# Optimization experiments

Hardware: AMD Instinct MI355X
Metric: run time of the kernel (lower is better)

Reference implementation:

```python
import math
import jax, jax.numpy as jnp
from jax import lax
import numpy as np

D_MODEL = 1024
BATCH = 8
SEQ = 4096
DEPTH = 4

MEM_LEN = 256
SSM_WIDTH = D_MODEL // 2
SSM_GROUP = 16
SSM_GROUPS = SSM_WIDTH // SSM_GROUP
SSM_STATE = 64
DT_MIN = 1e-3
DT_MAX = 1e-1
MLA_HEADS = 8
MLA_NOPE = 64
MLA_ROPE = 32
MLA_V = 64
MLA_Q_RANK = 256
MLA_KV_RANK = 128
MLA_WIDTH = MLA_HEADS * MLA_V
ROPE_THETA = 10000.0
Q_BLOCK = 128
X_HEADS = 4
X_HEAD_DIM = 128
X_WIDTH = X_HEADS * X_HEAD_DIM
N_BRANCH = 3
IN_WIDTHS = (SSM_WIDTH, SSM_WIDTH, MLA_Q_RANK, MLA_KV_RANK, MLA_ROPE, MLA_WIDTH, X_WIDTH, X_WIDTH, N_BRANCH * D_MODEL)
D_IN = sum(IN_WIDTHS)
ALPHA = (2 * DEPTH) ** 0.25
BETA = (8 * DEPTH) ** -0.25
NORM_EPS = 1e-5
POS_OFFSET_MAX = 1024


def _layer_norm(x, g, b):
    xf = x.astype(jnp.float32)
    mu = jnp.mean(xf, axis=-1, keepdims=True)
    var = jnp.mean(jnp.square(xf - mu), axis=-1, keepdims=True)
    y = (xf - mu) * lax.rsqrt(var + NORM_EPS) * g.astype(jnp.float32) + b.astype(jnp.float32)
    return y.astype(x.dtype)


def _rms_norm(x, g):
    xf = x.astype(jnp.float32)
    y = xf * lax.rsqrt(jnp.mean(jnp.square(xf), axis=-1, keepdims=True) + NORM_EPS) * g.astype(jnp.float32)
    return y.astype(x.dtype)


def _rope_tables(positions):
    inv_freq = ROPE_THETA ** (-jnp.arange(0, MLA_ROPE, 2, dtype=jnp.float32) / MLA_ROPE)
    ang = positions.astype(jnp.float32)[..., None] * inv_freq
    return jnp.cos(ang)[:, :, None, :], jnp.sin(ang)[:, :, None, :]


def _apply_rope(t, cos, sin):
    tf = t.astype(jnp.float32)
    t1, t2 = jnp.split(tf, 2, axis=-1)
    out = jnp.concatenate([t1 * cos - t2 * sin, t1 * sin + t2 * cos], axis=-1)
    return out.astype(t.dtype)


def _complex_scan_combine(e1, e2):
    a1r, a1i, b1r, b1i = e1
    a2r, a2i, b2r, b2i = e2
    ar = a1r * a2r - a1i * a2i
    ai = a1r * a2i + a1i * a2r
    br = a2r * b1r - a2i * b1i + b2r
    bi = a2r * b1i + a2i * b1r + b2i
    return ar, ai, br, bi


def _s5_ssm(u, a_re, a_im, log_dt, b_re, b_im, c_re, c_im, d_skip):
    bsz, s, _ = u.shape
    f32 = jnp.float32
    uf = u.astype(f32).reshape(bsz, s, SSM_GROUPS, SSM_GROUP)
    dt = jnp.exp(log_dt.astype(f32))[:, None]
    lr, li = a_re.astype(f32), a_im.astype(f32)
    mag = jnp.exp(lr * dt)
    lb_re = mag * jnp.cos(li * dt)
    lb_im = mag * jnp.sin(li * dt)
    nr, ni = lb_re - 1.0, lb_im
    den = lr * lr + li * li
    f_re = (nr * lr + ni * li) / den
    f_im = (ni * lr - nr * li) / den
    br, bi = b_re.astype(f32), b_im.astype(f32)
    bb_re = f_re[..., None] * br - f_im[..., None] * bi
    bb_im = f_re[..., None] * bi + f_im[..., None] * br
    bu_re = jnp.einsum('bsgc,gpc->bsgp', uf, bb_re)
    bu_im = jnp.einsum('bsgc,gpc->bsgp', uf, bb_im)
    a_re_t = jnp.broadcast_to(lb_re, bu_re.shape)
    a_im_t = jnp.broadcast_to(lb_im, bu_im.shape)
    _, _, h_re, h_im = lax.associative_scan(_complex_scan_combine, (a_re_t, a_im_t, bu_re, bu_im), axis=1)
    y = (jnp.einsum('bsgp,gcp->bsgc', h_re, c_re.astype(f32))
         - jnp.einsum('bsgp,gcp->bsgc', h_im, c_im.astype(f32)))
    y = y.reshape(bsz, s, SSM_WIDTH) + d_skip.astype(f32) * u.astype(f32)
    return y.astype(u.dtype)


def _s5_glu(y, w_glu, b_glu):
    g = jax.nn.gelu(y)
    a, b = jnp.split(g @ w_glu + b_glu, 2, axis=-1)
    return a * jax.nn.sigmoid(b)


def _mla_attention(c_q, c_kv, k_rope_in, q_norm, w_uq, kv_norm, w_ukv, cos, sin):
    bsz, s, _ = c_q.shape
    q = (_rms_norm(c_q, q_norm) @ w_uq).reshape(bsz, s, MLA_HEADS, MLA_NOPE + MLA_ROPE)
    q_nope = q[..., :MLA_NOPE]
    q_rope = _apply_rope(q[..., MLA_NOPE:], cos, sin)
    kv = (_rms_norm(c_kv, kv_norm) @ w_ukv).reshape(bsz, s, MLA_HEADS, MLA_NOPE + MLA_V)
    k_nope, v = kv[..., :MLA_NOPE], kv[..., MLA_NOPE:]
    k_rope = _apply_rope(k_rope_in[:, :, None, :], cos, sin)[:, :, 0, :]
    scale = (MLA_NOPE + MLA_ROPE) ** -0.5
    neg = jnp.finfo(jnp.float32).min
    outs = []
    for blk in range(s // Q_BLOCK):
        q0 = blk * Q_BLOCK
        kend = q0 + Q_BLOCK
        sc = (jnp.einsum('bqhd,bkhd->bhqk', q_nope[:, q0:kend], k_nope[:, :kend])
              + jnp.einsum('bqhr,bkr->bhqk', q_rope[:, q0:kend], k_rope[:, :kend]))
        sc = sc.astype(jnp.float32) * scale
        causal = (q0 + jnp.arange(Q_BLOCK))[:, None] >= jnp.arange(kend)[None, :]
        p = jax.nn.softmax(jnp.where(causal, sc, neg), axis=-1)
        outs.append(jnp.einsum('bhqk,bkhd->bqhd', p.astype(v.dtype), v[:, :kend]))
    return jnp.concatenate(outs, axis=1).reshape(bsz, s, MLA_WIDTH)


def _memory_attention(q_in, mem, w_mem_kv):
    bsz, s, _ = q_in.shape
    m = mem.shape[1]
    kv = (mem @ w_mem_kv).reshape(bsz, m, 2, X_HEADS, X_HEAD_DIM)
    k, v = kv[:, :, 0], kv[:, :, 1]
    q = q_in.reshape(bsz, s, X_HEADS, X_HEAD_DIM)
    sc = jnp.einsum('bshd,bmhd->bhsm', q, k).astype(jnp.float32) * X_HEAD_DIM ** -0.5
    p = jax.nn.softmax(sc, axis=-1)
    return jnp.einsum('bhsm,bmhd->bshd', p.astype(v.dtype), v).reshape(bsz, s, X_WIDTH)


def setup_inputs(seed: int = 0) -> dict:
    key = jax.random.key(seed)
    ks = jax.random.split(key, 26)
    f32 = jnp.float32

    def nrm(k, shape, scale):
        return scale * jax.random.normal(k, shape, f32)

    x = nrm(ks[0], (BATCH, SEQ, D_MODEL), 1.0)
    mem = nrm(ks[1], (BATCH, MEM_LEN, D_MODEL), 1.0)
    offsets = jax.random.randint(ks[2], (BATCH, 1), 0, POS_OFFSET_MAX, dtype=jnp.int32)
    positions = offsets + jnp.arange(SEQ, dtype=jnp.int32)[None, :]
    w_in = nrm(ks[3], (DEPTH, D_MODEL, D_IN), D_MODEL ** -0.5)
    b_gate = nrm(ks[4], (DEPTH, N_BRANCH * D_MODEL), 0.01)
    ssm_a_re = -0.5 + nrm(ks[5], (DEPTH, SSM_GROUPS, SSM_STATE), 0.01)
    ssm_a_im = math.pi * jnp.arange(SSM_STATE, dtype=f32) + nrm(ks[6], (DEPTH, SSM_GROUPS, SSM_STATE), 0.01)
    ssm_log_dt = jax.random.uniform(ks[7], (DEPTH, SSM_GROUPS), f32, math.log(DT_MIN), math.log(DT_MAX))
    ssm_b_re = nrm(ks[8], (DEPTH, SSM_GROUPS, SSM_STATE, SSM_GROUP), (2 * SSM_GROUP) ** -0.5)
    ssm_b_im = nrm(ks[9], (DEPTH, SSM_GROUPS, SSM_STATE, SSM_GROUP), (2 * SSM_GROUP) ** -0.5)
    ssm_c_re = nrm(ks[10], (DEPTH, SSM_GROUPS, SSM_GROUP, SSM_STATE), (2 * SSM_STATE) ** -0.5)
    ssm_c_im = nrm(ks[11], (DEPTH, SSM_GROUPS, SSM_GROUP, SSM_STATE), (2 * SSM_STATE) ** -0.5)
    ssm_d = nrm(ks[12], (DEPTH, SSM_WIDTH), 1.0)
    w_glu = nrm(ks[13], (DEPTH, SSM_WIDTH, 2 * SSM_WIDTH), SSM_WIDTH ** -0.5)
    b_glu = nrm(ks[14], (DEPTH, 2 * SSM_WIDTH), 0.01)
    mla_q_norm = 1.0 + nrm(ks[15], (DEPTH, MLA_Q_RANK), 0.01)
    w_uq = nrm(ks[16], (DEPTH, MLA_Q_RANK, MLA_HEADS * (MLA_NOPE + MLA_ROPE)), MLA_Q_RANK ** -0.5)
    mla_kv_norm = 1.0 + nrm(ks[17], (DEPTH, MLA_KV_RANK), 0.01)
    w_ukv = nrm(ks[18], (DEPTH, MLA_KV_RANK, MLA_HEADS * (MLA_NOPE + MLA_V)), MLA_KV_RANK ** -0.5)
    w_mem_kv = nrm(ks[19], (DEPTH, D_MODEL, 2 * X_WIDTH), D_MODEL ** -0.5)
    p_ssm = nrm(ks[20], (DEPTH, SSM_WIDTH, D_MODEL), BETA * SSM_WIDTH ** -0.5)
    p_mla = nrm(ks[21], (DEPTH, MLA_WIDTH, D_MODEL), BETA * MLA_WIDTH ** -0.5)
    p_mem = nrm(ks[22], (DEPTH, X_WIDTH, D_MODEL), BETA * X_WIDTH ** -0.5)
    w_out = nrm(ks[23], (DEPTH, D_MODEL, D_MODEL), BETA * D_MODEL ** -0.5)
    ln_g = 1.0 + nrm(ks[24], (DEPTH, D_MODEL), 0.01)
    ln_b = nrm(ks[25], (DEPTH, D_MODEL), 0.01)
    return {'x': x, 'mem': mem, 'positions': positions, 'w_in': w_in, 'b_gate': b_gate,
            'ssm_a_re': ssm_a_re, 'ssm_a_im': ssm_a_im, 'ssm_log_dt': ssm_log_dt,
            'ssm_b_re': ssm_b_re, 'ssm_b_im': ssm_b_im, 'ssm_c_re': ssm_c_re, 'ssm_c_im': ssm_c_im,
            'ssm_d': ssm_d, 'w_glu': w_glu, 'b_glu': b_glu,
            'mla_q_norm': mla_q_norm, 'w_uq': w_uq, 'mla_kv_norm': mla_kv_norm, 'w_ukv': w_ukv,
            'w_mem_kv': w_mem_kv, 'p_ssm': p_ssm, 'p_mla': p_mla, 'p_mem': p_mem,
            'w_out': w_out, 'ln_g': ln_g, 'ln_b': ln_b}


def reference(x, mem, positions, w_in, b_gate, ssm_a_re, ssm_a_im, ssm_log_dt, ssm_b_re, ssm_b_im,
              ssm_c_re, ssm_c_im, ssm_d, w_glu, b_glu, mla_q_norm, w_uq, mla_kv_norm, w_ukv,
              w_mem_kv, p_ssm, p_mla, p_mem, w_out, ln_g, ln_b):
    bsz, s, d = x.shape
    cos, sin = _rope_tables(positions)
    split_points = np.cumsum(IN_WIDTHS)[:-1].tolist()
    for l in range(DEPTH):
        proj = x @ w_in[l]
        u, z_ssm, c_q, c_kv, k_rope, z_mla, q_mem, z_mem, gate_logits = jnp.split(proj, split_points, axis=-1)
        gates = jax.nn.sigmoid((gate_logits + b_gate[l]).astype(jnp.float32)).astype(x.dtype)
        gates = gates.reshape(bsz, s, N_BRANCH, d)
        y_ssm = _s5_ssm(u, ssm_a_re[l], ssm_a_im[l], ssm_log_dt[l], ssm_b_re[l], ssm_b_im[l],
                        ssm_c_re[l], ssm_c_im[l], ssm_d[l])
        y_ssm = _s5_glu(y_ssm, w_glu[l], b_glu[l]) * jax.nn.silu(z_ssm)
        y_mla = _mla_attention(c_q, c_kv, k_rope, mla_q_norm[l], w_uq[l], mla_kv_norm[l], w_ukv[l], cos, sin)
        y_mla = y_mla * jax.nn.silu(z_mla)
        y_mem = _memory_attention(q_mem, mem, w_mem_kv[l]) * jax.nn.silu(z_mem)
        merged = (gates[:, :, 0] * (y_ssm @ p_ssm[l])
                  + gates[:, :, 1] * (y_mla @ p_mla[l])
                  + gates[:, :, 2] * (y_mem @ p_mem[l]))
        x = _layer_norm(ALPHA * x + merged @ w_out[l], ln_g[l], ln_b[l])
    return x
```

## Files before the change

### kernel.hip

```cpp
#include <hip/hip_runtime.h>
#include <hip/hip_cooperative_groups.h>
#include <cstdio>
#include <cstdint>
namespace cg = cooperative_groups;

#ifndef MK_MULTI
#define MK_MULTI 0
#endif

#ifndef PROBE_JOB
#define PROBE_JOB 0
#endif
#ifndef K1MASK
#define K1MASK 15
#endif
#ifndef PHMASK
#define PHMASK 255
#endif
#define LAS __attribute__((address_space(3)))
typedef unsigned short bf16_t;
typedef short bf16x8 __attribute__((ext_vector_type(8)));
typedef float f32x2 __attribute__((ext_vector_type(2)));
typedef float f32x4 __attribute__((ext_vector_type(4)));
typedef float f32x16 __attribute__((ext_vector_type(16)));
// ... 289 lines not shown
#pragma unroll
        for (int n = 0; n < 2; ++n) { ba[n] = *(const f32x4*)(bglu + j0 + 4 * n); bb[n] = *(const f32x4*)(bglu + 512 + j0 + 4 * n); }
#pragma unroll
        for (int ai = 0; ai < 2; ++ai)
#pragma unroll
            for (int m = 0; m < 4; ++m) { bf16_t* p = PA + (size_t)EPI_ROW(u, ai, m) * PAW + C_ZS + j0; const u32x4 z = *(const u32x4*)p; float y[8];
#pragma unroll
                for (int n = 0; n < 2; ++n) { const f32x4 a = acc[ai][0][m][n] + ba[n], b = acc[ai][1][m][n] + bb[n];
#pragma unroll
                    for (int e = 0; e < 4; ++e) y[4 * n + e] = a[e] * sigmoidf_(b[e]); }
                u32x4 w; w.x = cvtpk(y[0] * bflo(z.x), y[1] * bfhi(z.x)); w.y = cvtpk(y[2] * bflo(z.y), y[3] * bfhi(z.y)); w.z = cvtpk(y[4] * bflo(z.z), y[5] * bfhi(z.z)); w.w = cvtpk(y[6] * bflo(z.w), y[7] * bfhi(z.w));
                *(u32x4*)p = w; asm volatile("" ::: "memory"); }
    }
};
struct EpiMerge {
    bf16_t* G; bf16_t* O; int ldo;
    __device__ __forceinline__ bool keep(const Unit& u) const { return u.sub < 2; }
    __device__ __forceinline__ void operator()(Acc& acc, const Unit& u, int wr, int wc, int fr, int fq) const {
        const int sub = u.sub;
#pragma unroll
        for (int ai = 0; ai < 2; ++ai)
#pragma unroll
            for (int m = 0; m < 4; ++m) { bf16_t* rowp = G + (size_t)EPI_ROW(u, ai, m) * PAW + EPI_COL(u, 0);
#pragma unroll
                for (int bj = 0; bj < 2; ++bj) { const u32x4 ga = *(const u32x4*)(rowp + bj * 128 + sub * 1024);
                    float f[8] = {bflo(ga.x), bfhi(ga.x), bflo(ga.y), bfhi(ga.y), bflo(ga.z), bfhi(ga.z), bflo(ga.w), bfhi(ga.w)};
                    if (sub < 2) { const u32x4 gb = *(const u32x4*)(rowp + bj * 128 + (sub + 1) * 1024);
                        const float d[8] = {bflo(gb.x), bfhi(gb.x), bflo(gb.y), bfhi(gb.y), bflo(gb.z), bfhi(gb.z), bflo(gb.w), bfhi(gb.w)};
#pragma unroll
                        for (int e = 0; e < 8; ++e) f[e] = f[e] / fmaxf(d[e], 1e-30f); }
                    f32x4 v0 = acc[ai][bj][m][0], v1 = acc[ai][bj][m][1];
#pragma unroll
                    for (int e = 0; e < 4; ++e) { v0[e] *= f[e]; v1[e] *= f[4 + e]; }
                    acc[ai][bj][m][0] = v0; acc[ai][bj][m][1] = v1;
                    if (sub == 2) { u32x4 w; w.x = cvtpk(v0[0], v0[1]); w.y = cvtpk(v0[2], v0[3]); w.z = cvtpk(v1[0], v1[1]); w.w = cvtpk(v1[2], v1[3]); *(u32x4*)(O + (size_t)EPI_ROW(u, ai, m) * ldo + EPI_COL(u, bj)) = w; } } }
    }
};
struct MergeOrder {
    int G, c; const char* PA; const char* WP;
    __device__ bool next(int i, Unit& u) const {
        const int tile = (i / 3) * G + c; if (tile >= 512) return false;
        u.sub = i % 3; u.pm = tile >> 2; u.pn = tile & 3;
        const int colA = (u.sub == 0) ? C_ZS : (u.sub == 1) ? C_ZM : C_ZX;
        u.a = PA + ((size_t)u.pm * 256 * PAW + colA) * 2; u.b = WP + (size_t)u.sub * (1024 * 512 * 2) + (size_t)u.pn * (256 * 512 * 2); return true;
    }
};
struct EpiOut {
    const float* xres; float* out;
    __device__ __forceinline__ bool keep(const Unit&) const { return false; }
    __device__ __forceinline__ void operator()(Acc& acc, const Unit& u, int wr, int wc, int fr, int fq) const {
#pragma unroll
        for (int ai = 0; ai < 2; ++ai)
#pragma unroll
            for (int m = 0; m < 4; ++m) { const size_t off = (size_t)EPI_ROW(u, ai, m) * DM + EPI_COL(u, 0);
#pragma unroll
                for (int bj = 0; bj < 2; ++bj)
#pragma unroll
                    for (int n = 0; n < 2; ++n) { const f32x4 x = *(const f32x4*)(xres + off + bj * 128 + 4 * n); *(f32x4*)(out + off + bj * 128 + 4 * n) = x * ALPHA + acc[ai][bj][m][n]; } }
    }
};
}

#define MFMA32(a, b, c) __builtin_amdgcn_mfma_f32_32x32x16_bf16((a), (b), (c), 0, 0, 0)
template <int DQK, int DK1, int DV, bool CAUSAL>
__device__ __forceinline__ void attn_unit(LAS unsigned char* lds, const bf16_t* Q, int ldq, const bf16_t* K1, int ldk1, const bf16_t* K2, int ldk2,
                                          const bf16_t* V, int ldv, bf16_t* ZO, int ldo, int q0, int nt) {
    constexpr int KROW = (DQK + 8) * 2, VROW = 136, KBUF = 64 * KROW, VBUF = DV * VROW, BUF = KBUF + VBUF;
    constexpr int KCH = DQK / 8, VCH = DV / 8, NKL = (64 * KCH + 511) / 512, NVL = (64 * VCH) / 512, NS = DQK / 16, NDB = DV / 32;
    int tid = threadIdx.x; asm volatile("" : "+v"(tid));
    const int lane = tid & 63, r = lane & 31, h = lane >> 5, w = __builtin_amdgcn_readfirstlane(tid >> 6);
    bf16x8 qf[NS];
    { const bf16_t* qrow = Q + (size_t)(q0 + 32 * w + r) * ldq + 8 * h;
#pragma unroll
      for (int s = 0; s < NS; ++s) qf[s] = *(const bf16x8*)(qrow + 16 * s); }
    f32x16 o[NDB];
#pragma unroll
    for (int db = 0; db < NDB; ++db)
#pragma unroll
        for (int i = 0; i < 16; ++i) o[db][i] = 0.f;
    float mref = 0.f, lrun = 0.f;
    f32x16 negm;
#pragma unroll
    for (int i = 0; i < 16; ++i) negm[i] = 0.f;
    u32x4 kreg[NKL], vreg[NVL];
#define ATT_LOAD(t) do { \
    _Pragma("unroll") for (int i_ = 0; i_ < NKL; ++i_) { const int c_ = tid + 512 * i_; if (c_ < 64 * KCH) { const int row_ = c_ / KCH, col_ = 8 * (c_ % KCH); const size_t kv_ = (size_t)(64 * (t) + row_); \
        const bf16_t* src_ = (col_ < DK1) ? K1 + kv_ * ldk1 + col_ : K2 + kv_ * ldk2 + (col_ - DK1); kreg[i_] = *(const u32x4*)src_; } } \
    _Pragma("unroll") for (int i_ = 0; i_ < NVL; ++i_) { const int c_ = tid + 512 * i_; const int row_ = c_ / VCH, ch_ = c_ % VCH; vreg[i_] = *(const u32x4*)(V + (size_t)(64 * (t) + row_) * ldv + 8 * ch_); } } while (0)
#define ATT_STORE(buf) do { LAS unsigned char* kb_ = lds + (buf) * BUF; LAS unsigned char* vb_ = kb_ + KBUF; \
    _Pragma("unroll") for (int i_ = 0; i_ < NKL; ++i_) { const int c_ = tid + 512 * i_; if (c_ < 64 * KCH) { const int row_ = c_ / KCH, col_ = 8 * (c_ % KCH); *(LAS u32x4*)(kb_ + row_ * KROW + col_ * 2) = kreg[i_]; } } \
    _Pragma("unroll") for (int i_ = 0; i_ < NVL; ++i_) { const int c_ = tid + 512 * i_; const int row_ = c_ / VCH, ch_ = c_ % VCH; const u32x4 v_ = vreg[i_]; LAS unsigned char* p_ = vb_ + (8 * ch_) * VROW + row_ * 2; \
        *(LAS bf16_t*)(p_) = (bf16_t)(v_.x & 0xffff); *(LAS bf16_t*)(p_ + VROW) = (bf16_t)(v_.x >> 16); *(LAS bf16_t*)(p_ + 2 * VROW) = (bf16_t)(v_.y & 0xffff); *(LAS bf16_t*)(p_ + 3 * VROW) = (bf16_t)(v_.y >> 16); \
        *(LAS bf16_t*)(p_ + 4 * VROW) = (bf16_t)(v_.z & 0xffff); *(LAS bf16_t*)(p_ + 5 * VROW) = (bf16_t)(v_.z >> 16); *(LAS bf16_t*)(p_ + 6 * VROW) = (bf16_t)(v_.w & 0xffff); *(LAS bf16_t*)(p_ + 7 * VROW) = (bf16_t)(v_.w >> 16); } } while (0)
    ATT_LOAD(0); ATT_STORE(0); __syncthreads();
    const int qg = q0 + 32 * w + r;
    bool first = true;
    for (int t = 0; t < nt; ++t) {
        const int buf = t & 1;
        if (t + 1 < nt) ATT_LOAD(t + 1);
        const bool active = !CAUSAL || (64 * t <= q0 + 32 * w + 31);
        if (active) {
            LAS unsigned char* kb = lds + buf * BUF; LAS unsigned char* vb = kb + KBUF;
            f32x16 s0 = negm, s1 = negm;
#pragma unroll
            for (int s = 0; s < NS; ++s) { const bf16x8 k0 = *(const LAS bf16x8*)(kb + r * KROW + (16 * s + 8 * h) * 2); const bf16x8 k1 = *(const LAS bf16x8*)(kb + (32 + r) * KROW + (16 * s + 8 * h) * 2);
                s0 = MFMA32(k0, qf[s], s0); s1 = MFMA32(k1, qf[s], s1); }
            if (CAUSAL && (64 * t + 63 > q0 + 32 * w)) {
#pragma unroll
                for (int i = 0; i < 16; ++i) { const int kv = 64 * t + crow(i, h); if (kv > qg) s0[i] = -1e30f; if (kv + 32 > qg) s1[i] = -1e30f; } }
            float mx = fmaxf(fmaxf(s0[0], s1[0]), s0[1]);
#pragma unroll
            for (int i = 2; i < 16; i += 2) mx = fmaxf(fmaxf(mx, s0[i]), s0[i + 1]);
#pragma unroll
            for (int i = 1; i < 16; i += 2) mx = fmaxf(fmaxf(mx, s1[i]), s1[(i + 1) & 15]);
            mx = fmaxf(mx, __shfl_xor(mx, 32));
            if (first || __any(mx > 8.0f)) {
                const float dl = first ? mx : fmaxf(mx, 0.f); first = false; mref += dl;
                const float alpha = __builtin_amdgcn_exp2f(-dl); lrun *= alpha;
#pragma unroll
                for (int i = 0; i < 16; ++i) { s0[i] -= dl; s1[i] -= dl; negm[i] = -mref; }
#pragma unroll
                for (int db = 0; db < NDB; ++db)
#pragma unroll
                    for (int i = 0; i < 16; ++i) o[db][i] *= alpha;
            }
            float ps = 0.f;
#pragma unroll
            for (int i = 0; i < 16; ++i) { s0[i] = __builtin_amdgcn_exp2f(s0[i]); s1[i] = __builtin_amdgcn_exp2f(s1[i]); ps += s0[i] + s1[i]; }
            lrun += ps;
            bf16x8 pf[4];
#pragma unroll
            for (int s = 0; s < 2; ++s) { u32x4 a, b;
                a.x = cvtpk(s0[8 * s], s0[8 * s + 1]); a.y = cvtpk(s0[8 * s + 2], s0[8 * s + 3]); a.z = cvtpk(s0[8 * s + 4], s0[8 * s + 5]); a.w = cvtpk(s0[8 * s + 6], s0[8 * s + 7]);
                b.x = cvtpk(s1[8 * s], s1[8 * s + 1]); b.y = cvtpk(s1[8 * s + 2], s1[8 * s + 3]); b.z = cvtpk(s1[8 * s + 4], s1[8 * s + 5]); b.w = cvtpk(s1[8 * s + 6], s1[8 * s + 7]);
                pf[s] = __builtin_bit_cast(bf16x8, a); pf[2 + s] = __builtin_bit_cast(bf16x8, b); }
#pragma unroll
            for (int db = 0; db < NDB; ++db)
#pragma unroll
                for (int ks = 0; ks < 4; ++ks) {
                    const LAS unsigned char* vp = vb + (32 * db + r) * VROW + (16 * ks + 4 * h) * 2;
                    const u32x2 lo = *(const LAS u32x2*)vp, hi = *(const LAS u32x2*)(vp + 16);
                    u32x4 vv; vv.x = lo.x; vv.y = lo.y; vv.z = hi.x; vv.w = hi.y;
                    o[db] = MFMA32(__builtin_bit_cast(bf16x8, vv), pf[ks], o[db]); }
        }
        if (t + 1 < nt) ATT_STORE(buf ^ 1);
        __syncthreads();
    }
#undef ATT_LOAD
#undef ATT_STORE
    const float lt = lrun + __shfl_xor(lrun, 32), inv = 1.0f / lt;
#pragma unroll
    for (int db = 0; db < NDB; ++db)
#pragma unroll
        for (int g4 = 0; g4 < 4; ++g4) { bf16_t* zp = ZO + (size_t)qg * ldo + 32 * db + 8 * g4 + 4 * h; const u32x2 z = *(const u32x2*)zp;
            u32x2 wv; wv.x = cvtpk(o[db][4 * g4] * inv * bflo(z.x), o[db][4 * g4 + 1] * inv * bfhi(z.x)); wv.y = cvtpk(o[db][4 * g4 + 2] * inv * bflo(z.y), o[db][4 * g4 + 3] * inv * bfhi(z.y));
            *(u32x2*)zp = wv; }
}

template <bool OUT>
__device__ __forceinline__ void ssm_task(LAS unsigned char* wl, int task, bf16_t* PA, const unsigned char* tab, const float* dskip, f32x2* SS) {
    int lane = threadIdx.x & 63; asm volatile("" : "+v"(lane));
    const int r = lane & 31, h = lane >> 5, row16 = lane & 15, quad = lane >> 4;
    const int chunk = task & 7, g = (task >> 3) & 31, b = task >> 8;
    const bf16_t* BBt = (const bf16_t*)tab; const bf16_t* CMt = (const bf16_t*)(tab + 128 * 1024);
    const f32x2* LAM = (const f32x2*)(tab + 256 * 1024); const f32x2* LAML = (const f32x2*)(tab + 272 * 1024);
    bf16x8 bbf[4], cmf[4];
#pragma unroll
    for (int nb = 0; nb < 4; ++nb) bbf[nb] = *(const bf16x8*)(BBt + ((size_t)(g * 128 + 32 * nb + r)) * 16 + 8 * h);
    if (OUT) {
#pragma unroll
        for (int ks = 0; ks < 4; ++ks) cmf[ks] = *(const bf16x8*)(CMt + ((size_t)(g * 16 + row16)) * 128 + 32 * ks + 8 * quad);
    }
    const f32x2 lam = LAM[g * 64 + lane];
    const float dsk = OUT ? dskip[16 * g + row16] : 0.f;
    float hr = 0.f, hi = 0.f;
    f32x2* ssb = SS + ((size_t)(b * 32 + g) * SSM_NC) * 64 + lane;
    if (OUT) { const f32x2 lL = LAML[g * 64 + lane];
        for (int k = 0; k < chunk; ++k) { const f32x2 s = ssb[(size_t)k * 64]; const float nr = lL.x * hr - lL.y * hi + s.x, ni = lL.x * hi + lL.y * hr + s.y; hr = nr; hi = ni; } }
    LAS float* W = (LAS float*)wl;
    const size_t tokc = (size_t)b * SEQ + chunk * SSM_L;
    bf16x8 uf = *(const bf16x8*)(PA + (tokc + r) * PAW + C_U + 16 * g + 8 * h);
    for (int sub = 0; sub < SSM_L / 32; ++sub) {
        const size_t tok0 = tokc + sub * 32;
        bf16x8 ufn = uf;
        if (sub + 1 < SSM_L / 32) ufn = *(const bf16x8*)(PA + (tok0 + 32 + r) * PAW + C_U + 16 * g + 8 * h);
        bf16_t uv[2][4];
        if (OUT) {
#pragma unroll
            for (int mb = 0; mb < 2; ++mb)
#pragma unroll
                for (int j = 0; j < 4; ++j) uv[mb][j] = PA[(tok0 + 16 * mb + 4 * quad + j) * PAW + C_U + 16 * g + row16];
        }
#pragma unroll
        for (int nb = 0; nb < 4; ++nb) { f32x16 z;
#pragma unroll
            for (int i = 0; i < 16; ++i) z[i] = 0.f;
            const f32x16 bu = MFMA32(uf, bbf[nb], z);
#pragma unroll
            for (int i = 0; i < 16; ++i) W[crow(i, h) * 132 + 32 * nb + r] = bu[i]; }
        LDS_WAIT();
        f32x2 bq[32];
#pragma unroll
        for (int t = 0; t < 32; ++t) bq[t] = *(const LAS f32x2*)(W + t * 132 + 2 * lane);
        LDS_WAIT();
#pragma unroll
        for (int t = 0; t < 32; ++t) { const float nr = lam.x * hr - lam.y * hi + bq[t].x, ni = lam.x * hi + lam.y * hr + bq[t].y; hr = nr; hi = ni;
            if (OUT) *(LAS unsigned*)((LAS unsigned char*)W + t * 528 + 4 * lane) = cvtpk(hr, hi); }
        if (OUT) {
            LDS_WAIT();
#pragma unroll
            for (int mb = 0; mb < 2; ++mb) { f32x4 acc = (f32x4){0.f, 0.f, 0.f, 0.f};
#pragma unroll
                for (int ks = 0; ks < 4; ++ks) { const bf16x8 af = *(const LAS bf16x8*)((LAS unsigned char*)W + (16 * mb + row16) * 528 + (32 * ks + 8 * quad) * 2);
                    acc = __builtin_amdgcn_mfma_f32_16x16x32_bf16(af, cmf[ks], acc, 0, 0, 0); }
#pragma unroll
                for (int j = 0; j < 4; ++j) { bf16_t* p = PA + (tok0 + 16 * mb + 4 * quad + j) * PAW + C_U + 16 * g + row16; const float y = acc[j] + dsk * bf2f(uv[mb][j]); *p = f2bf(gelu_tanh(y)); } }
            LDS_WAIT();
        }
        uf = ufn;
    }
    if (!OUT) ssb[(size_t)chunk * 64] = (f32x2){hr, hi};
}

enum { MAT_PLAIN = 0, MAT_WIN = 1, MAT_WGLU = 2, MAT_WUQ = 3 };
__device__ __forceinline__ void cvt_item(const float* W, int ldw, int K, bf16_t* WT, int mat, int item, int nblk, LAS float* scr, int lane, const float* kscale) {
    const int kb = item / nblk, nb = item % nblk, k0 = 64 * kb, n0 = 32 * nb, n = n0 + (lane & 31);
    int src = n; float sc = 1.f;
    if (mat == MAT_WIN) {
        if (n < 1408) src = n; else if (n < 1440) { const int j = n - 1408; src = 1408 + ((j & 1) ? 16 + (j >> 1) : (j >> 1)); } else if (n < 1536) src = -1; else src = n - 96;
        if (n >= C_QX && n < C_ZX) sc = QMEM_SCALE;
    } else if (mat == MAT_WGLU) { const int pn = n >> 8, bj = (n >> 7) & 1, i = n & 127; src = bj * 512 + 128 * pn + i; }
    else if (mat == MAT_WUQ) { const int hd = n / 96; int d = n % 96; if (d >= 64) { const int j = d - 64; d = 64 + ((j & 1) ? 16 + (j >> 1) : (j >> 1)); } src = 96 * hd + d; sc = MLA_SCALE; }
// ... 76 lines not shown
        unsigned nloc = b.st[0], nx = b.st[1];
        if (nloc == 0u) { xcd_barrier_complete(bar, b.x, nloc, nx); b.st[0] = nloc; b.st[1] = nx; }
        const unsigned old = xb_add(&bar[XB_XSUB(b.x)], 1u);
        const unsigned gen = old / nloc;
        if (old + 1u == (gen + 1u) * nloc) {
            __builtin_amdgcn_fence(__ATOMIC_RELEASE, "agent");
            asm volatile("s_waitcnt vmcnt(0)" ::: "memory");
            const unsigned og = xb_add(&bar[XB_TOP], 1u);
            const unsigned tg = og / nx;
            if (og + 1u == (tg + 1u) * nx) xb_add(&bar[XB_TOPGEN], 1u);
            else XB_SPIN(xb_ld(&bar[XB_TOPGEN]) == tg, bar);
            __builtin_amdgcn_fence(__ATOMIC_ACQUIRE, "agent");
            xb_add(&bar[XB_XGEN(b.x)], 1u);
            asm volatile("s_waitcnt vmcnt(0)" ::: "memory");
        } else {
            XB_SPIN(xb_ld(&bar[XB_XGEN(b.x)]) == gen, bar);
            __builtin_amdgcn_fence(__ATOMIC_ACQUIRE, "agent");
            asm volatile("s_waitcnt vmcnt(0)" ::: "memory");
        }
    }
    __syncthreads();
}
constexpr int NWAVES = 8, LDS_BYTES = 147456, LDS_BARST = 147392;
constexpr size_t WS_CTL = 0, CTL_BYTES = 16384;
constexpr int N_PHASES = 1 + 7 * DEPTH;

__global__ void __launch_bounds__(NWAVES * 64, 2) mk_fwd(Args args) {
    extern __shared__ __attribute__((aligned(16))) unsigned char lds_raw[];
    LAS unsigned char* lds = (LAS unsigned char*)lds_raw;
    const int G = gridDim.x, cu = blockIdx.x, NGW = G * NWAVES;
    unsigned char* ws = args.ws;
#if !MK_MULTI
    if (threadIdx.x < 2) ((LAS unsigned*)(lds + LDS_BARST))[threadIdx.x] = 0u;
    __syncthreads();
    const XcdBarrier gbar = xcd_barrier_post((unsigned*)(ws + WS_CTL), (volatile LAS unsigned*)(lds + LDS_BARST));
#endif
    bf16_t* XB = (bf16_t*)(ws + WS_XB); bf16_t* PA = (bf16_t*)(ws + WS_PA); bf16_t* RG = (bf16_t*)(ws + WS_R);
    bf16_t* QB = (bf16_t*)(ws + WS_R + R_Q); bf16_t* KN = (bf16_t*)(ws + WS_R + R_KN); bf16_t* KR = (bf16_t*)(ws + WS_R + R_KR); bf16_t* VB = (bf16_t*)(ws + WS_R + R_V);
    bf16_t* MEMB = (bf16_t*)(ws + WS_MEMB); bf16_t* MEMKV = (bf16_t*)(ws + WS_MEMKV);
    float* SQP = (float*)(ws + WS_SQP); float* SKP = (float*)(ws + WS_SKP); float* ROPE = (float*)(ws + WS_ROPE); f32x2* SS = (f32x2*)(ws + WS_SS);
    unsigned char* wb = ws + WS_WB;
    bf16_t* DUMMY = (bf16_t*)(ws + WS_R + 120 * MiB);
    const float* xin = (const float*)args.in[0];
    float* out = args.out;

    if (args.ph_lo == 0 && (PHMASK & 1)) {
        int tid = threadIdx.x; asm volatile("" : "+v"(tid));
        const int lane = tid & 63, wave = __builtin_amdgcn_readfirstlane(tid >> 6), gw = cu * NWAVES + wave;

            convert_layer(args, 0, (LAS float*)(lds + wave * 16384), gw, NGW, lane);
            { const size_t n4 = (size_t)MTOK * DM / 4;
              for (size_t i = (size_t)cu * 512 + tid; i < n4; i += (size_t)G * 512) { const f32x4 v = ((const f32x4*)xin)[i]; u32x2 w; w.x = cvtpk(v[0], v[1]); w.y = cvtpk(v[2], v[3]); ((u32x2*)XB)[i] = w; } }
            { const size_t n4 = (size_t)NB * MEML * DM / 4; const float* mem = (const float*)args.in[1];
              for (size_t i = (size_t)cu * 512 + tid; i < n4; i += (size_t)G * 512) { const f32x4 v = ((const f32x4*)mem)[i]; u32x2 w; w.x = cvtpk(v[0], v[1]); w.y = cvtpk(v[2], v[3]); ((u32x2*)MEMB)[i] = w; } }
            { const int* pos = (const int*)args.in[2];
              for (int i = cu * 512 + tid; i < MTOK * 16; i += G * 512) { const int m = i >> 4, f = i & 15; const double invf = exp(-(double)f * (9.210340371976184 / 16.0)); double c, s; cossin_d((double)pos[m] * invf, c, s);
                  ROPE[(size_t)i * 2] = (float)c; ROPE[(size_t)i * 2 + 1] = (float)s; } }
            {
              for (int i = cu * 512 + tid; i < DEPTH * 32 * 64; i += G * 512) { const int p = i & 63, g = (i >> 6) & 31, l = i >> 11;
                  unsigned char* tab = ws + WS_TAB + (size_t)l * TAB_L; bf16_t* BBt = (bf16_t*)tab; bf16_t* CMt = (bf16_t*)(tab + 128 * 1024); f32x2* LAM = (f32x2*)(tab + 256 * 1024); f32x2* LAML = (f32x2*)(tab + 272 * 1024);
                  const double dt = exp((double)((const float*)args.in[7])[l * 32 + g]); const double lr = ((const float*)args.in[5])[(l * 32 + g) * 64 + p], li = ((const float*)args.in[6])[(l * 32 + g) * 64 + p];
                  const double mag = exp(lr * dt); double c, s; cossin_d(li * dt, c, s); const double lbr = mag * c, lbi = mag * s, nr = lbr - 1.0, ni = lbi, den = lr * lr + li * li;
                  const double fre = (nr * lr + ni * li) / den, fim = (ni * lr - nr * li) / den;
                  const float* bre = (const float*)args.in[8] + ((size_t)(l * 32 + g) * 64 + p) * 16; const float* bim = (const float*)args.in[9] + ((size_t)(l * 32 + g) * 64 + p) * 16;
                  for (int cc = 0; cc < 16; ++cc) { const double br = bre[cc], bi = bim[cc]; BBt[((size_t)g * 128 + 2 * p) * 16 + cc] = f2bf((float)(fre * br - fim * bi)); BBt[((size_t)g * 128 + 2 * p + 1) * 16 + cc] = f2bf((float)(fre * bi + fim * br)); }
                  const float* cre = (const float*)args.in[10] + (size_t)(l * 32 + g) * 16 * 64; const float* cim = (const float*)args.in[11] + (size_t)(l * 32 + g) * 16 * 64;
                  for (int cc = 0; cc < 16; ++cc) { CMt[((size_t)g * 16 + cc) * 128 + 2 * p] = f2bf(cre[cc * 64 + p]); CMt[((size_t)g * 16 + cc) * 128 + 2 * p + 1] = f2bf(-cim[cc * 64 + p]); }
                  LAM[g * 64 + p] = (f32x2){(float)lbr, (float)lbi};
                  const double magL = exp(lr * dt * (double)SSM_L); double cL, sL; cossin_d(li * dt * (double)SSM_L, cL, sL); LAML[g * 64 + p] = (f32x2){(float)(magL * cL), (float)(magL * sL)}; } }
#if !MK_MULTI
        if (args.ph_hi > 1) { __threadfence(); cg::this_grid().sync(); }
#endif
    }
    for (int ph = (args.ph_lo > 1 ? args.ph_lo : 1); ph < args.ph_hi; ++ph) {
        int tid = threadIdx.x; asm volatile("" : "+v"(tid));
        const int lane = tid & 63, wave = __builtin_amdgcn_readfirstlane(tid >> 6), gw = cu * NWAVES + wave;
        {
            const int l = (ph - 1) / 7, k = (ph - 1) % 7;
            const unsigned char* tab = ws + WS_TAB + (size_t)l * TAB_L;
            if (k == 0 && (PHMASK & 2)) {
#pragma unroll 1
                for (int rep = 0; rep < (PROBE_JOB == 1 ? 2 : 1); ++rep)
                { pg8::StaticOrder S; S.init(MTOK, PAW, G, cu, XB, DM, wb + WB_WIN, DM); pg8::EpiIn E{PA, SQP, SKP, KR, ROPE}; pg8::gemm_phase(lds, DM, DM, S, E); }
                { pg8::StaticOrder S; S.init(NB * MEML, 1024, G, cu, MEMB, DM, wb + WB_WMEM, DM); pg8::EpiPlain E{MEMKV, 1024}; pg8::gemm_phase(lds, DM, DM, S, E); }
            } else if (k == 1 && (PHMASK & 4)) {
                if (K1MASK & 1) { pg8::StaticOrder S; S.init(MTOK, 768, G, cu, PA + C_CQ, PAW, wb + WB_WUQ, 256); pg8::EpiQ E{QB, SQP, ROPE}; pg8::gemm_phase(lds, 256, PAW, S, E); }
                if (K1MASK & 2) { pg8::StaticOrder S; S.init(MTOK, 1024, G, cu, PA + C_CKV, PAW, wb + WB_WUKV, 128); pg8::EpiKV E{KN, VB, SKP}; pg8::gemm_phase(lds, 128, PAW, S, E); }
#pragma unroll 1
                for (int rep = 0; rep < (PROBE_JOB == 3 ? 2 : 1); ++rep)
                if (K1MASK & 4) for (int task = gw; task < NB * 32 * SSM_NC; task += NGW) ssm_task<false>(lds + wave * 16896, task, PA, tab, (const float*)args.in[12] + l * 512, SS);
                __syncthreads();
#pragma unroll 1
                for (int rep = 0; rep < (PROBE_JOB == 4 ? 2 : 1); ++rep)
                if (K1MASK & 8) for (int ui = cu; ui < NB * 4 * 16; ui += G) { const bool dummy = (PROBE_JOB == 4 && rep == 0); const int b = ui >> 6, hh = (ui >> 4) & 3, qb = ui & 15; const size_t t0 = (size_t)b * SEQ;
#pragma unroll 1
                    for (int e = 0; e < 2; ++e)
                    attn_unit<128, 128, 64, false>(lds, PA + t0 * PAW + C_QX + 128 * hh, PAW, MEMKV + (size_t)b * MEML * 1024 + 128 * hh, 1024, nullptr, 0,
                                                    MEMKV + (size_t)b * MEML * 1024 + 512 + 128 * hh + 64 * e, 1024, dummy ? DUMMY + t0 * 64 : PA + t0 * PAW + C_ZX + 128 * hh + 64 * e, dummy ? 64 : PAW, 256 * qb, MEML / 64); }
            } else if (k == 2 && (PHMASK & 8)) {
#pragma unroll 1
                for (int rep = 0; rep < (PROBE_JOB == 2 ? 2 : 1); ++rep)
                for (int pi = cu; pi < NB * 8 * 8; pi += G) { const bool dummy = (PROBE_JOB == 2 && rep == 0); const int bh = pi >> 3, j = pi & 7, b = bh >> 3, hh = bh & 7; const size_t t0 = (size_t)b * SEQ;
#pragma unroll 1
                    for (int e = 0; e < 2; ++e) { const int qb = e ? 15 - j : j;
                        attn_unit<96, 64, 64, true>(lds, QB + t0 * 768 + 96 * hh, 768, KN + t0 * 512 + 64 * hh, 512, KR + t0 * 32, 32, VB + t0 * 512 + 64 * hh, 512, dummy ? DUMMY + t0 * 64 : PA + t0 * PAW + C_ZM + 64 * hh, dummy ? 64 : PAW, 256 * qb, 4 * (qb + 1)); } }
                for (int task = gw; task < NB * 32 * SSM_NC; task += NGW) ssm_task<true>(lds + wave * 16896, task, PA, tab, (const float*)args.in[12] + l * 512, SS);
                __syncthreads();
            } else if (k == 3 && (PHMASK & 16)) {
#pragma unroll 1
                for (int rep = 0; rep < (PROBE_JOB == 5 ? 2 : 1); ++rep)
                { pg8::StaticOrder S; S.init(MTOK, PAW, G, cu, XB, DM, wb + WB_WIN + (size_t)PAW * DM * 2, DM); pg8::EpiGate E{RG, (const float*)args.in[4] + l * 3072}; pg8::gemm_phase(lds, DM, DM, S, E); }
                { pg8::StaticOrder S; S.init(MTOK, 1024, G, cu, PA + C_U, PAW, wb + WB_WGLU, 512); pg8::EpiGlu E{PA, (const float*)args.in[14] + l * 1024}; pg8::gemm_phase(lds, 512, PAW, S, E); }
            } else if (k == 4 && (PHMASK & 32)) {
#pragma unroll 1
                for (int rep = 0; rep < (PROBE_JOB == 9 ? 2 : 1); ++rep) { const bool dummy = (PROBE_JOB == 9 && rep == 0);
                pg8::MergeOrder S{G, cu, (const char*)PA, (const char*)(wb + WB_WP)}; pg8::EpiMerge E{RG, dummy ? XB : RG, dummy ? DM : PAW}; pg8::gemm_phase(lds, 512, PAW, S, E); }
            } else if (k == 5 && (PHMASK & 64)) {
#pragma unroll 1
                for (int rep = 0; rep < (PROBE_JOB == 8 ? 2 : 1); ++rep) { const bool dummy = (PROBE_JOB == 8 && rep == 0);
                pg8::StaticOrder S; S.init(MTOK, DM, G, cu, RG, PAW, wb + WB_WOUT, DM); pg8::EpiOut E{l == 0 ? xin : (const float*)out, dummy ? (float*)PA : out}; pg8::gemm_phase(lds, DM, PAW, S, E); }
            } else if (k == 6 && (PHMASK & 128)) {
                const float* lg = (const float*)args.in[24] + l * DM; const float* lb = (const float*)args.in[25] + l * DM;
                f32x4 gv[4], bv[4];
#pragma unroll
                for (int j = 0; j < 4; ++j) { gv[j] = ((const f32x4*)lg)[lane + 64 * j]; bv[j] = ((const f32x4*)lb)[lane + 64 * j]; }
#pragma unroll 1
                for (int rep = 0; rep < (PROBE_JOB == 7 ? 2 : 1); ++rep) { const bool dummy = (PROBE_JOB == 7 && rep == 0);
                for (int m = gw; m < MTOK; m += NGW) { f32x4* xr = (f32x4*)(out + (size_t)m * DM) + lane; f32x4* xw = dummy ? (f32x4*)((float*)PA + (size_t)m * DM) + lane : xr; f32x4 v[4]; float s = 0.f;
#pragma unroll
                    for (int j = 0; j < 4; ++j) { v[j] = xr[64 * j]; s += (v[j][0] + v[j][1]) + (v[j][2] + v[j][3]); }
                    const float mean = wave_sum(s) * (1.f / DM); float s2 = 0.f;
#pragma unroll
                    for (int j = 0; j < 4; ++j) { v[j] = v[j] - mean; s2 += (v[j][0] * v[j][0] + v[j][1] * v[j][1]) + (v[j][2] * v[j][2] + v[j][3] * v[j][3]); }
                    const float rstd = 1.f / sqrtf(wave_sum(s2) * (1.f / DM) + LN_EPS);
                    u32x2* xb = (u32x2*)((dummy ? RG : XB) + (size_t)m * DM) + lane;
#pragma unroll
                    for (int j = 0; j < 4; ++j) { const f32x4 y = v[j] * rstd * gv[j] + bv[j]; xw[64 * j] = y; u32x2 w; w.x = cvtpk(y[0], y[1]); w.y = cvtpk(y[2], y[3]); xb[64 * j] = w; } } }
                if (l + 1 < DEPTH) convert_layer(args, l + 1, (LAS float*)(lds + wave * 16384), gw, NGW, lane);
            }
        }
#if !MK_MULTI
        if (ph + 1 < args.ph_hi) { xcd_barrier(gbar); if (PROBE_JOB == 6) { xcd_barrier(gbar); xcd_barrier(gbar); } }
#endif
    }
}

extern "C" void kernel_launch(void* const* d_in, const int* in_sizes, int n_in, void* d_out, int out_size, void* d_ws, size_t ws_size, hipStream_t stream) {
    static int grid = 0;
    if (grid == 0) {
        if (n_in != 26 || out_size != MTOK * DM || ws_size < WS_END) { fprintf(stderr, "kernel_launch: unexpected sizes n_in %d out %d ws %zu\n", n_in, out_size, ws_size); grid = -1; return; }
        int dev = 0, cus = 0, per_cu = 0;
        hipGetDevice(&dev); hipDeviceGetAttribute(&cus, hipDeviceAttributeMultiprocessorCount, dev);
        hipFuncSetAttribute((const void*)mk_fwd, hipFuncAttributeMaxDynamicSharedMemorySize, LDS_BYTES);
        hipOccupancyMaxActiveBlocksPerMultiprocessor(&per_cu, (const void*)mk_fwd, NWAVES * 64, LDS_BYTES);
        if (per_cu < 1) { fprintf(stderr, "kernel_launch: occupancy query says %d blocks/CU\n", per_cu); per_cu = 1; }
        (void)hipGetLastError();
        grid = cus * 1;
    }
    if (grid < 0) return;
    Args a{};
    for (int i = 0; i < 26; ++i) a.in[i] = d_in[i];
    a.out = (float*)d_out; a.ws = (unsigned char*)d_ws;
#if MK_MULTI
    for (int ph = 0; ph < N_PHASES; ++ph) { a.ph_lo = ph; a.ph_hi = ph + 1; hipLaunchKernelGGL(mk_fwd, dim3(grid), dim3(NWAVES * 64), LDS_BYTES, stream, a); }
#else
    a.ph_lo = 0; a.ph_hi = N_PHASES;
    if (hipMemsetAsync((char*)d_ws + WS_CTL, 0, CTL_BYTES, stream) != hipSuccess) { fprintf(stderr, "kernel_launch: memset of barrier words failed\n"); return; }
    void* kargs[] = {&a};
    hipError_t e = hipLaunchCooperativeKernel((const void*)mk_fwd, dim3(grid), dim3(NWAVES * 64), kargs, LDS_BYTES, stream);
    if (e != hipSuccess) fprintf(stderr, "cooperative launch failed: %s (grid %d)\n", hipGetErrorString(e), grid);
#endif
}
```

Baseline: 5.864 ms.

## Double-buffer attention KV prefetch registers and rebalance memory-KV GEMM across phases

After: 5.679 ms. -3.2%, faster.

```diff
diff --git a/kernel.hip b/kernel.hip
--- a/kernel.hip
+++ b/kernel.hip
@@ -395,29 +395,41 @@
     f32x16 negm;
 #pragma unroll
     for (int i = 0; i < 16; ++i) negm[i] = 0.f;
-    u32x4 kreg[NKL], vreg[NVL];
-#define ATT_LOAD(t) do { \
+    u32x4 kA[NKL], vA[NVL], kB[NKL], vB[NVL];
+#define ATT_LOAD(t, kreg, vreg) do { \
     _Pragma("unroll") for (int i_ = 0; i_ < NKL; ++i_) { const int c_ = tid + 512 * i_; if (c_ < 64 * KCH) { const int row_ = c_ / KCH, col_ = 8 * (c_ % KCH); const size_t kv_ = (size_t)(64 * (t) + row_); \
         const bf16_t* src_ = (col_ < DK1) ? K1 + kv_ * ldk1 + col_ : K2 + kv_ * ldk2 + (col_ - DK1); kreg[i_] = *(const u32x4*)src_; } } \
     _Pragma("unroll") for (int i_ = 0; i_ < NVL; ++i_) { const int c_ = tid + 512 * i_; const int row_ = c_ / VCH, ch_ = c_ % VCH; vreg[i_] = *(const u32x4*)(V + (size_t)(64 * (t) + row_) * ldv + 8 * ch_); } } while (0)
-#define ATT_STORE(buf) do { LAS unsigned char* kb_ = lds + (buf) * BUF; LAS unsigned char* vb_ = kb_ + KBUF; \
+#define ATT_STORE(buf, kreg, vreg) do { LAS unsigned char* kb_ = lds + (buf) * BUF; LAS unsigned char* vb_ = kb_ + KBUF; \
     _Pragma("unroll") for (int i_ = 0; i_ < NKL; ++i_) { const int c_ = tid + 512 * i_; if (c_ < 64 * KCH) { const int row_ = c_ / KCH, col_ = 8 * (c_ % KCH); *(LAS u32x4*)(kb_ + row_ * KROW + col_ * 2) = kreg[i_]; } } \
     _Pragma("unroll") for (int i_ = 0; i_ < NVL; ++i_) { const int c_ = tid + 512 * i_; const int row_ = c_ / VCH, ch_ = c_ % VCH; const u32x4 v_ = vreg[i_]; LAS unsigned char* p_ = vb_ + (8 * ch_) * VROW + row_ * 2; \
         *(LAS bf16_t*)(p_) = (bf16_t)(v_.x & 0xffff); *(LAS bf16_t*)(p_ + VROW) = (bf16_t)(v_.x >> 16); *(LAS bf16_t*)(p_ + 2 * VROW) = (bf16_t)(v_.y & 0xffff); *(LAS bf16_t*)(p_ + 3 * VROW) = (bf16_t)(v_.y >> 16); \
         *(LAS bf16_t*)(p_ + 4 * VROW) = (bf16_t)(v_.z & 0xffff); *(LAS bf16_t*)(p_ + 5 * VROW) = (bf16_t)(v_.z >> 16); *(LAS bf16_t*)(p_ + 6 * VROW) = (bf16_t)(v_.w & 0xffff); *(LAS bf16_t*)(p_ + 7 * VROW) = (bf16_t)(v_.w >> 16); } } while (0)
-    ATT_LOAD(0); ATT_STORE(0); __syncthreads();
+#define ATT_BAR() asm volatile("s_waitcnt lgkmcnt(0)\n\ts_barrier" ::: "memory")
+    ATT_LOAD(0, kA, vA); ATT_STORE(0, kA, vA); ATT_LOAD(1, kA, vA); ATT_BAR();
     const int qg = q0 + 32 * w + r;
     bool first = true;
-    for (int t = 0; t < nt; ++t) {
-        const int buf = t & 1;
-        if (t + 1 < nt) ATT_LOAD(t + 1);
+    for (int t2 = 0; t2 < nt; t2 += 2) {
+#pragma unroll
+      for (int u = 0; u < 2; ++u) {
+        const int t = t2 + u, buf = u;
+        if (u == 0) { if (t + 2 < nt) ATT_LOAD(t + 2, kB, vB); } else { if (t + 2 < nt) ATT_LOAD(t + 2, kA, vA); }
         const bool active = !CAUSAL || (64 * t <= q0 + 32 * w + 31);
         if (active) {
             LAS unsigned char* kb = lds + buf * BUF; LAS unsigned char* vb = kb + KBUF;
             f32x16 s0 = negm, s1 = negm;
-#pragma unroll
-            for (int s = 0; s < NS; ++s) { const bf16x8 k0 = *(const LAS bf16x8*)(kb + r * KROW + (16 * s + 8 * h) * 2); const bf16x8 k1 = *(const LAS bf16x8*)(kb + (32 + r) * KROW + (16 * s + 8 * h) * 2);
-                s0 = MFMA32(k0, qf[s], s0); s1 = MFMA32(k1, qf[s], s1); }
+            bf16x8 kf[2 * NS];
+#pragma unroll
+            for (int s = 0; s < NS; ++s) { kf[2 * s] = *(const LAS bf16x8*)(kb + r * KROW + (16 * s + 8 * h) * 2); kf[2 * s + 1] = *(const LAS bf16x8*)(kb + (32 + r) * KROW + (16 * s + 8 * h) * 2); }
+            __builtin_amdgcn_sched_barrier(0);
+#pragma unroll
+            for (int s = 0; s < NS; ++s) { s0 = MFMA32(kf[2 * s], qf[s], s0); s1 = MFMA32(kf[2 * s + 1], qf[s], s1); }
+            u32x2 vlo[NDB * 4], vhi[NDB * 4];
+#pragma unroll
+            for (int db = 0; db < NDB; ++db)
+#pragma unroll
+                for (int ks = 0; ks < 4; ++ks) { const LAS unsigned char* vp = vb + (32 * db + r) * VROW + (16 * ks + 4 * h) * 2; vlo[db * 4 + ks] = *(const LAS u32x2*)vp; vhi[db * 4 + ks] = *(const LAS u32x2*)(vp + 16); }
+            __builtin_amdgcn_sched_barrier(0);
             if (CAUSAL && (64 * t + 63 > q0 + 32 * w)) {
 #pragma unroll
                 for (int i = 0; i < 16; ++i) { const int kv = 64 * t + crow(i, h); if (kv > qg) s0[i] = -1e30f; if (kv + 32 > qg) s1[i] = -1e30f; } }
@@ -426,7 +438,7 @@
             for (int i = 2; i < 16; i += 2) mx = fmaxf(fmaxf(mx, s0[i]), s0[i + 1]);
 #pragma unroll
             for (int i = 1; i < 16; i += 2) mx = fmaxf(fmaxf(mx, s1[i]), s1[(i + 1) & 15]);
-            mx = fmaxf(mx, __shfl_xor(mx, 32));
+            { const auto rr = __builtin_amdgcn_permlane32_swap(__float_as_uint(mx), __float_as_uint(mx), false, false); mx = fmaxf(__uint_as_float(rr[0]), __uint_as_float(rr[1])); }
             if (first || __any(mx > 8.0f)) {
                 const float dl = first ? mx : fmaxf(mx, 0.f); first = false; mref += dl;
                 const float alpha = __builtin_amdgcn_exp2f(-dl); lrun *= alpha;
@@ -451,16 +463,16 @@
             for (int db = 0; db < NDB; ++db)
 #pragma unroll
                 for (int ks = 0; ks < 4; ++ks) {
-                    const LAS unsigned char* vp = vb + (32 * db + r) * VROW + (16 * ks + 4 * h) * 2;
-                    const u32x2 lo = *(const LAS u32x2*)vp, hi = *(const LAS u32x2*)(vp + 16);
-                    u32x4 vv; vv.x = lo.x; vv.y = lo.y; vv.z = hi.x; vv.w = hi.y;
+                    u32x4 vv; vv.x = vlo[db * 4 + ks].x; vv.y = vlo[db * 4 + ks].y; vv.z = vhi[db * 4 + ks].x; vv.w = vhi[db * 4 + ks].y;
                     o[db] = MFMA32(__builtin_bit_cast(bf16x8, vv), pf[ks], o[db]); }
         }
-        if (t + 1 < nt) ATT_STORE(buf ^ 1);
-        __syncthreads();
+        if (u == 0) ATT_STORE(1, kA, vA); else { if (t + 1 < nt) ATT_STORE(0, kB, vB); }
+        ATT_BAR();
+      }
     }
 #undef ATT_LOAD
 #undef ATT_STORE
+#undef ATT_BAR
     const float lt = lrun + __shfl_xor(lrun, 32), inv = 1.0f / lt;
 #pragma unroll
     for (int db = 0; db < NDB; ++db)
@@ -703,14 +715,15 @@
 #pragma unroll 1
                 for (int rep = 0; rep < (PROBE_JOB == 1 ? 2 : 1); ++rep)
                 { pg8::StaticOrder S; S.init(MTOK, PAW, G, cu, XB, DM, wb + WB_WIN, DM); pg8::EpiIn E{PA, SQP, SKP, KR, ROPE}; pg8::gemm_phase(lds, DM, DM, S, E); }
-                { pg8::StaticOrder S; S.init(NB * MEML, 1024, G, cu, MEMB, DM, wb + WB_WMEM, DM); pg8::EpiPlain E{MEMKV, 1024}; pg8::gemm_phase(lds, DM, DM, S, E); }
             } else if (k == 1 && (PHMASK & 4)) {
+                { pg8::StaticOrder S; S.init(NB * MEML, 1024, G, (G == 256) ? (cu >= 128 ? cu - 128 : 1 << 20) : cu, MEMB, DM, wb + WB_WMEM, DM); pg8::EpiPlain E{MEMKV, 1024}; pg8::gemm_phase(lds, DM, DM, S, E); }
                 if (K1MASK & 1) { pg8::StaticOrder S; S.init(MTOK, 768, G, cu, PA + C_CQ, PAW, wb + WB_WUQ, 256); pg8::EpiQ E{QB, SQP, ROPE}; pg8::gemm_phase(lds, 256, PAW, S, E); }
                 if (K1MASK & 2) { pg8::StaticOrder S; S.init(MTOK, 1024, G, cu, PA + C_CKV, PAW, wb + WB_WUKV, 128); pg8::EpiKV E{KN, VB, SKP}; pg8::gemm_phase(lds, 128, PAW, S, E); }
 #pragma unroll 1
                 for (int rep = 0; rep < (PROBE_JOB == 3 ? 2 : 1); ++rep)
                 if (K1MASK & 4) for (int task = gw; task < NB * 32 * SSM_NC; task += NGW) ssm_task<false>(lds + wave * 16896, task, PA, tab, (const float*)args.in[12] + l * 512, SS);
                 __syncthreads();
+            } else if (k == 2 && (PHMASK & 8)) {
 #pragma unroll 1
                 for (int rep = 0; rep < (PROBE_JOB == 4 ? 2 : 1); ++rep)
                 if (K1MASK & 8) for (int ui = cu; ui < NB * 4 * 16; ui += G) { const bool dummy = (PROBE_JOB == 4 && rep == 0); const int b = ui >> 6, hh = (ui >> 4) & 3, qb = ui & 15; const size_t t0 = (size_t)b * SEQ;
@@ -718,7 +731,6 @@
                     for (int e = 0; e < 2; ++e)
                     attn_unit<128, 128, 64, false>(lds, PA + t0 * PAW + C_QX + 128 * hh, PAW, MEMKV + (size_t)b * MEML * 1024 + 128 * hh, 1024, nullptr, 0,
                                                     MEMKV + (size_t)b * MEML * 1024 + 512 + 128 * hh + 64 * e, 1024, dummy ? DUMMY + t0 * 64 : PA + t0 * PAW + C_ZX + 128 * hh + 64 * e, dummy ? 64 : PAW, 256 * qb, MEML / 64); }
-            } else if (k == 2 && (PHMASK & 8)) {
 #pragma unroll 1
                 for (int rep = 0; rep < (PROBE_JOB == 2 ? 2 : 1); ++rep)
                 for (int pi = cu; pi < NB * 8 * 8; pi += G) { const bool dummy = (PROBE_JOB == 2 && rep == 0); const int bh = pi >> 3, j = pi & 7, b = bh >> 3, hh = bh & 7; const size_t t0 = (size_t)b * SEQ;
```
